# Kernel optimization log

Hardware: AMD Instinct MI355X
Metric: run time of the kernel (lower is better)

The kernel has to match this reference:

```python
import math
import jax, jax.numpy as jnp
from jax import lax
import numpy as np

D_MODEL = 2048
BATCH = 2
SEQ = 16384
DEPTH = 2

S5_WIDTH = D_MODEL // 4
S5_GROUP = 16
S5_GROUPS = S5_WIDTH // S5_GROUP
S5_STATE = 64
HEAD_DIM = 64
ATTN_HEADS = 8
ATTN_KV_HEADS = 2
ATTN_WIDTH = ATTN_HEADS * HEAD_DIM
IDX_HEADS = 4
IDX_DIM = 64
TOPK_MAX = 256
Q_BLOCK = 128
SSD_WIDTH = D_MODEL // 2
SSD_HEAD_DIM = 64
SSD_HEADS = SSD_WIDTH // SSD_HEAD_DIM
SSD_GROUPS = 2
SSD_STATE = 128
SSD_CONV = 4
SSD_CHUNK = 128
SSD_XBC = SSD_WIDTH + 2 * SSD_GROUPS * SSD_STATE
MEM_LEN = 256
MEM_HEADS = 4
MEM_WIDTH = MEM_HEADS * HEAD_DIM
N_BRANCH = 4
ROPE_THETA = 500000.0
ROPE_DIM = HEAD_DIM // 4
DEEPNORM_ALPHA = (2 * DEPTH) ** 0.25
DEEPNORM_BETA = (8 * DEPTH) ** -0.25
LN_EPS = 1e-5
RMS_EPS = 1e-5

SPLITS = (
    ('s5_u', S5_WIDTH), ('s5_z', S5_WIDTH),
    ('att_q', ATTN_WIDTH), ('att_k', ATTN_KV_HEADS * HEAD_DIM), ('att_v', ATTN_KV_HEADS * HEAD_DIM), ('att_z', ATTN_WIDTH),
    ('idx_q', IDX_HEADS * IDX_DIM), ('idx_k', IDX_DIM), ('idx_w', IDX_HEADS),
    ('ssd_z', SSD_WIDTH), ('ssd_xbc', SSD_XBC), ('ssd_dt', SSD_HEADS),
    ('mem_q', MEM_WIDTH), ('mem_z', MEM_WIDTH),
    ('gates', N_BRANCH * D_MODEL),
)
IN_WIDTH = sum(w for _, w in SPLITS)


def split_columns(h):
    offs = np.cumsum([w for _, w in SPLITS])[:-1].tolist()
    return dict(zip([n for n, _ in SPLITS], jnp.split(h, offs, axis=-1)))


def layer_norm(x, g, b):
    xf = x.astype(jnp.float32)
    mu = jnp.mean(xf, -1, keepdims=True)
    var = jnp.mean(jnp.square(xf - mu), -1, keepdims=True)
    return ((xf - mu) * lax.rsqrt(var + LN_EPS) * g + b).astype(x.dtype)


def partial_rope(x, pos):
    half = ROPE_DIM // 2
    inv = ROPE_THETA ** (-jnp.arange(half, dtype=jnp.float32) * 2.0 / ROPE_DIM)
    ang = pos.astype(jnp.float32)[:, :, None, None] * inv
    cos, sin = jnp.cos(ang), jnp.sin(ang)
    xr = x[..., :ROPE_DIM].astype(jnp.float32)
    x1, x2 = xr[..., :half], xr[..., half:]
    rot = jnp.concatenate([x1 * cos - x2 * sin, x2 * cos + x1 * sin], -1).astype(x.dtype)
    return jnp.concatenate([rot, x[..., ROPE_DIM:]], -1)


def _complex_affine_combine(e1, e2):
    a1r, a1i, b1r, b1i = e1
    a2r, a2i, b2r, b2i = e2
    ar = a2r * a1r - a2i * a1i
    ai = a2r * a1i + a2i * a1r
    br = a2r * b1r - a2i * b1i + b2r
    bi = a2r * b1i + a2i * b1r + b2i
    return (ar, ai, br, bi)


def s5_mixer(u, lam_re, lam_im, log_dt, b_re, b_im, c_re, c_im, d_skip, w_glu, b_glu):
    bsz, L, _ = u.shape
    f32 = jnp.float32
    uf = u.reshape(bsz, L, S5_GROUPS, S5_GROUP).astype(f32)
    dt = jnp.exp(log_dt.astype(f32))[:, None]
    lr, li = lam_re.astype(f32), lam_im.astype(f32)
    mag = jnp.exp(lr * dt)
    ar, ai = mag * jnp.cos(li * dt), mag * jnp.sin(li * dt)
    den = lr * lr + li * li
    nr, ni = ar - 1.0, ai
    fr, fi = (nr * lr + ni * li) / den, (ni * lr - nr * li) / den
    bbr = fr[..., None] * b_re - fi[..., None] * b_im
    bbi = fr[..., None] * b_im + fi[..., None] * b_re
    bu_r = jnp.einsum('blgh,gph->blgp', uf, bbr.astype(f32))
    bu_i = jnp.einsum('blgh,gph->blgp', uf, bbi.astype(f32))
    a_r = jnp.broadcast_to(ar, bu_r.shape)
    a_i = jnp.broadcast_to(ai, bu_r.shape)
    _, _, s_r, s_i = lax.associative_scan(_complex_affine_combine, (a_r, a_i, bu_r, bu_i), axis=1)
    y = (jnp.einsum('blgp,ghp->blgh', s_r, c_re.astype(f32))
         - jnp.einsum('blgp,ghp->blgh', s_i, c_im.astype(f32))
         + d_skip.astype(f32) * uf)
    y = jax.nn.gelu(y.reshape(bsz, L, S5_WIDTH))
    y = y * jax.nn.sigmoid(y @ w_glu.astype(f32) + b_glu.astype(f32))
    return y.astype(u.dtype)


def dsa_attention(q, k, v, qi, ki, wi):
    bsz, L = q.shape[:2]
    f32 = jnp.float32
    topk = min(TOPK_MAX, L // 4)
    nb = L // Q_BLOCK
    grp = ATTN_HEADS // ATTN_KV_HEADS
    key_pos = jnp.arange(L)
    kif = ki.astype(f32)

    def blockify(t):
        return jnp.moveaxis(t.reshape((bsz, nb, Q_BLOCK) + t.shape[2:]), 1, 0)

    def block(args):
        qb, qib, wib, start = args
        qpos = start + jnp.arange(Q_BLOCK)
        visible = key_pos[None, :] <= qpos[:, None]
        s = jax.nn.relu(jnp.einsum('bqhd,bsd->bqhs', qib.astype(f32), kif))
        score = jnp.einsum('bqhs,bqh->bqs', s, wib.astype(f32))
        score = jnp.where(visible[None], score, -jnp.inf)
        _, sel = lax.top_k(score, topk)
        valid = sel <= qpos[None, :, None]
        kg = jax.vmap(lambda kk, ii: kk[ii])(k, sel)
        vg = jax.vmap(lambda vv, ii: vv[ii])(v, sel)
        qg = qb.reshape(bsz, Q_BLOCK, ATTN_KV_HEADS, grp, HEAD_DIM)
        logits = jnp.einsum('bqgjd,bqkgd->bqgjk', qg, kg).astype(f32) * (HEAD_DIM ** -0.5)
        logits = jnp.where(valid[:, :, None, None, :], logits, -jnp.inf)
        p = jax.nn.softmax(logits, axis=-1).astype(vg.dtype)
        o = jnp.einsum('bqgjk,bqkgd->bqgjd', p, vg)
        return o.reshape(bsz, Q_BLOCK, ATTN_WIDTH)

    starts = jnp.arange(nb) * Q_BLOCK
    out = lax.map(block, (blockify(q), blockify(qi), blockify(wi), starts))
    return jnp.moveaxis(out, 0, 1).reshape(bsz, L, ATTN_WIDTH)


def causal_depthwise_conv(x, w, b):
    y = lax.conv_general_dilated(x, w[:, None, :].astype(x.dtype), window_strides=(1,),
                                 padding=[(SSD_CONV - 1, 0)], dimension_numbers=('NWC', 'WIO', 'NWC'),
                                 feature_group_count=x.shape[-1])
    return y + b


def ssd_mixer(z, xbc, dt_raw, conv_w, conv_b, dt_bias, a_log, d_skip, norm_g):
    bsz, L, _ = xbc.shape
    f32 = jnp.float32
    hpg = SSD_HEADS // SSD_GROUPS
    nc = L // SSD_CHUNK
    xbc = jax.nn.silu(causal_depthwise_conv(xbc, conv_w, conv_b))
    xs, bm, cm = jnp.split(xbc, [SSD_WIDTH, SSD_WIDTH + SSD_GROUPS * SSD_STATE], axis=-1)
    x5 = xs.reshape(bsz, nc, SSD_CHUNK, SSD_GROUPS, hpg, SSD_HEAD_DIM).astype(f32)
    bm = bm.reshape(bsz, nc, SSD_CHUNK, SSD_GROUPS, SSD_STATE).astype(f32)
    cm = cm.reshape(bsz, nc, SSD_CHUNK, SSD_GROUPS, SSD_STATE).astype(f32)
    dt = jax.nn.softplus(dt_raw.astype(f32) + dt_bias.astype(f32))
    dt = dt.reshape(bsz, nc, SSD_CHUNK, SSD_GROUPS, hpg)
    a = -jnp.exp(a_log.astype(f32)).reshape(SSD_GROUPS, hpg)
    acs = jnp.cumsum(jnp.moveaxis(dt * a, 2, -1), axis=-1)
    xdt = x5 * dt[..., None]
    idx = jnp.arange(SSD_CHUNK)
    causal = idx[:, None] >= idx[None, :]
    seg = acs[..., :, None] - acs[..., None, :]
    lmat = jnp.exp(jnp.where(causal, seg, -jnp.inf))
    cb = jnp.einsum('bclgn,bcsgn->bcgls', cm, bm)
    y_diag = jnp.einsum('bcgls,bcgjls,bcsgjp->bclgjp', cb, lmat, xdt)
    decay_states = jnp.exp(acs[..., -1:] - acs)
    states = jnp.einsum('bclgn,bcgjl,bclgjp->bcgjpn', bm, decay_states, xdt)
    chunk_decay = jnp.exp(acs[..., -1])

    def step(h, inp):
        st, dec = inp
        return h * dec[..., None, None] + st, h

    h0 = jnp.zeros_like(states[:, 0])
    _, prev = lax.scan(step, h0, (jnp.moveaxis(states, 1, 0), jnp.moveaxis(chunk_decay, 1, 0)))
    prev = jnp.moveaxis(prev, 0, 1)
    y_off = jnp.einsum('bclgn,bcgjpn,bcgjl->bclgjp', cm, prev, jnp.exp(acs))
    y = y_diag + y_off + x5 * d_skip.astype(f32).reshape(SSD_GROUPS, hpg)[..., None]
    y = y.reshape(bsz, L, SSD_WIDTH) * jax.nn.silu(z.astype(f32))
    yg = y.reshape(bsz, L, SSD_GROUPS, SSD_WIDTH // SSD_GROUPS)
    yg = yg * lax.rsqrt(jnp.mean(yg * yg, -1, keepdims=True) + RMS_EPS)
    return (yg.reshape(bsz, L, SSD_WIDTH) * norm_g.astype(f32)).astype(z.dtype)


def memory_attention(q, k, v):
    logits = jnp.einsum('blhd,bmhd->bhlm', q, k).astype(jnp.float32) * (HEAD_DIM ** -0.5)
    p = jax.nn.softmax(logits, axis=-1).astype(v.dtype)
    return jnp.einsum('bhlm,bmhd->blhd', p, v)


def nrm(k, shape, scale):
    return jax.random.normal(k, shape, jnp.float32) * scale


def setup_inputs(seed: int = 0) -> dict:
    key = jax.random.key(seed)
    ks = list(jax.random.split(key, 32))
    nd = DEPTH
    G, P, H = S5_GROUPS, S5_STATE, S5_GROUP
    x = nrm(ks[0], (BATCH, SEQ, D_MODEL), 1.0)
    mem = nrm(ks[1], (BATCH, MEM_LEN, D_MODEL), 1.0)
    positions = (jax.random.randint(ks[2], (BATCH, 1), 0, 4096) + jnp.arange(SEQ)[None, :]).astype(jnp.int32)
    w_in = nrm(ks[3], (nd, D_MODEL, IN_WIDTH), D_MODEL ** -0.5)
    b_gate = nrm(ks[4], (nd, N_BRANCH * D_MODEL), 0.02)
    s5_lam_re = -0.5 + nrm(ks[5], (nd, G, P), 0.01)
    s5_lam_im = math.pi * jnp.arange(P, dtype=jnp.float32) + nrm(ks[6], (nd, G, P), 0.01)
    s5_log_dt = jax.random.uniform(ks[7], (nd, G), jnp.float32, math.log(1e-3), math.log(1e-1))
    s5_b_re = nrm(ks[8], (nd, G, P, H), (2 * H) ** -0.5)
    s5_b_im = nrm(ks[9], (nd, G, P, H), (2 * H) ** -0.5)
    s5_c_re = nrm(ks[10], (nd, G, H, P), (2 * P) ** -0.5)
    s5_c_im = nrm(ks[11], (nd, G, H, P), (2 * P) ** -0.5)
    s5_d = nrm(ks[12], (nd, G, H), 1.0)
    s5_w_glu = nrm(ks[13], (nd, S5_WIDTH, S5_WIDTH), S5_WIDTH ** -0.5)
    s5_b_glu = nrm(ks[14], (nd, S5_WIDTH), 0.02)
    ssd_conv_w = nrm(ks[15], (nd, SSD_CONV, SSD_XBC), SSD_CONV ** -0.5)
# ... rest of the reference not shown
```

## Files before the change

### kernel.hip

```cpp
#include <hip/hip_runtime.h>
#include <hip/hip_cooperative_groups.h>
#include <cstdio>
#include <cmath>
namespace cg = cooperative_groups;

#ifndef MK_COOP
#define MK_COOP 1
#endif
#ifndef PROBE_MASK
#define PROBE_MASK 0
#endif

typedef unsigned short bf;
typedef short bf16x8 __attribute__((ext_vector_type(8)));
typedef float f32x16 __attribute__((ext_vector_type(16)));
typedef float f32x4 __attribute__((ext_vector_type(4)));

#define TT 32768
#define LSEQ 16384
#define DM 2048
#define INW 13908
#define PW 5760
#define C_S5U 0
#define C_S5Z 512
#define C_ATQ 1024
#define C_ATK 1536
#define C_ATV 1664
#define C_ATZ 1792
#define C_IDQ 2304
#define C_IDK 2560
#define C_IDW 2624
#define C_SSZ 2640
#define C_XBC 3664
#define C_SDT 5200
#define C_MEQ 5216
#define C_MEZ 5472
#define YW 2304
#define Y_S5 0
#define Y_ATT 512
#define Y_SSD 1024
#define Y_MEM 2048
#define CAP 480
#define HALF_LDS 77824

struct Params {
  const float *x, *mem; const int* pos;
  const float *w_in, *b_gate, *lam_re, *lam_im, *log_dt, *b_re, *b_im, *c_re, *c_im, *s5_d, *w_glu, *b_glu,
      *conv_w, *conv_b, *dt_bias, *a_log, *ssd_d, *norm_g, *mem_w_kv, *w_br_s5, *w_br_attn, *w_br_ssd, *w_br_mem,
      *w_out, *ln_g, *ln_b;
  float* out;
  bf *WinT, *WbrT, *WoutT, *WgluT, *WmemT, *memb, *xb, *P, *Y, *YG, *KIF, *MK, *MVT, *CM, *KVC, *GS;
  float *ST, *CS, *END, *CD, *SB, *SA;
  float inv[8];
};

__device__ __forceinline__ float ozero() { float z = 0.f; asm volatile("" : "+v"(z)); return z; }
__device__ __forceinline__ int otid_full() { int t = threadIdx.x; asm volatile("" : "+v"(t)); return t; }
__device__ __forceinline__ int otid() { return otid_full() & 255; }
#define HB (__builtin_amdgcn_readfirstlane(otid_full() >> 8))
#define VB ((int)blockIdx.x * 2 + HB)
#define G2 ((int)gridDim.x * 2)
__device__ __forceinline__ float bf2f(bf v) { return __uint_as_float(((unsigned)v) << 16); }
__device__ __forceinline__ float bflo(unsigned u) { return __uint_as_float(u << 16); }
__device__ __forceinline__ float bfhi(unsigned u) { return __uint_as_float(u & 0xFFFF0000u); }
__device__ __forceinline__ unsigned pk2(float lo, float hi) {
  unsigned r; asm("v_cvt_pk_bf16_f32 %0, %1, %2" : "=v"(r) : "v"(lo), "v"(hi)); return r;
}
__device__ __forceinline__ bf f2bf(float f) { return (bf)(pk2(f, 0.f) & 0xFFFFu); }
__device__ __forceinline__ float sigmoidf_(float x) { return 1.f / (1.f + __expf(-x)); }
__device__ __forceinline__ float siluf_(float x) { return x / (1.f + __expf(-x)); }
__device__ __forceinline__ float geluf_(float x) {
  float u = 0.7978845608028654f * (x + 0.044715f * x * x * x);
  float t = 1.f - 2.f / (1.f + __expf(2.f * u));
  return 0.5f * x * (1.f + t);
}
__device__ __forceinline__ f32x16 mfma32(bf16x8 a, bf16x8 b, f32x16 c) { return __builtin_amdgcn_mfma_f32_32x32x16_bf16(a, b, c, 0, 0, 0); }
__device__ __forceinline__ f32x4 mfma16(bf16x8 a, bf16x8 b, f32x4 c) { return __builtin_amdgcn_mfma_f32_16x16x32_bf16(a, b, c, 0, 0, 0); }

__device__ __forceinline__ bool tile_map(int L, int nMt, int nNt, int SM, int SN, int& tm, int& tn) {
  int per = SM * SN; int x = L & 7; int jj = L >> 3; int sl = jj / per; int j = jj - sl * per; int S = sl * 8 + x;
  int nSn = nNt / SN; int NS = (nMt / SM) * nSn;
  if (S >= NS) return false;
  int mg = S / nSn, ng = S - mg * nSn;
  tm = mg * SM + j / SN; tn = ng * SN + j % SN; return true;
}

typedef unsigned u32x4 __attribute__((ext_vector_type(4)));
struct GStage { u32x4 a0, a1, b0, b1; };
#define G_LOAD(S, ko) { S.a0 = *(const u32x4*)(ga + (ko)); S.a1 = *(const u32x4*)(ga + a64 + (ko)); S.b0 = *(const u32x4*)(gb + (ko)); S.b1 = *(const u32x4*)(gb + b64 + (ko)); }
#define G_WRITE(S, base) { *(u32x4*)(sA + (base) + woff) = S.a0; *(u32x4*)(sA + (base) + woff + 5120) = S.a1; *(u32x4*)(sB + (base) + woff) = S.b0; *(u32x4*)(sB + (base) + woff + 5120) = S.b1; }
#define G_ITER(kt, cur, S)                                                          \
  {                                                                                 \
    _Pragma("unroll") for (int ks = 0; ks < 2; ks++) {                              \
      bf16x8 a0 = *(const bf16x8*)(sA + (cur) + aoff + ks * 32);                    \
      bf16x8 a1 = *(const bf16x8*)(sA + (cur) + aoff + 2560 + ks * 32);             \
      bf16x8 b0 = *(const bf16x8*)(sB + (cur) + boff + ks * 32);                    \
      bf16x8 b1 = *(const bf16x8*)(sB + (cur) + boff + 2560 + ks * 32);             \
      acc[0][0] = mfma32(b0, a0, acc[0][0]);                                        \
      acc[0][1] = mfma32(b1, a0, acc[0][1]);                                        \
      acc[1][0] = mfma32(b0, a1, acc[1][0]);                                        \
      acc[1][1] = mfma32(b1, a1, acc[1][1]);                                        \
    }                                                                               \
    if ((kt) + 1 < nk) {                                                            \
      G_WRITE(S, 10240 - (cur))                                                     \
      if ((kt) + 1 + D < nk) G_LOAD(S, ((kt) + 1 + D) * 32)                         \
    }                                                                               \
    __syncthreads();                                                                \
  }
template <int D>
__device__ __forceinline__ void gemm_acc(const bf* __restrict__ A, int lda, const bf* __restrict__ Bt, int ldb, int K,
                                         f32x16 (&acc)[2][2], char* sm) {
  const int tid = otid(), lane = tid & 63, w = tid >> 6, wr = w >> 1, wc = w & 1, r32 = lane & 31, h5 = lane >> 5;
  const int lrow = tid >> 2, lch = tid & 3;
  const bf* ga = A + (size_t)lrow * lda + lch * 8;
  const bf* gb = Bt + (size_t)lrow * ldb + lch * 8;
  const size_t a64 = (size_t)64 * lda, b64 = (size_t)64 * ldb;
  const int nk = K >> 5;
  char* sA = sm; char* sB = sm + 20480;
  const int woff = lrow * 80 + lch * 16;
  const int aoff = (wr * 64 + r32) * 80 + h5 * 16, boff = (wc * 64 + r32) * 80 + h5 * 16;
  GStage S0, S1, S2, S3;
  G_LOAD(S0, 0) G_LOAD(S1, 32)
  if (D == 4) { G_LOAD(S2, 64) G_LOAD(S3, 96) }
  G_WRITE(S0, 0)
  if (D < nk) G_LOAD(S0, D * 32)
  __syncthreads();
// ... 96 lines not shown
  pm = fm + ((wgid % nig) % gsz); pn = (wgid % nig) / gsz; return true;
}

__device__ __forceinline__ void transpose_tile(const float* __restrict__ src, int R, int C, bf* __restrict__ dst, int ldd, int off, int tile, bf* sm) {
  const int tilesC = (C + 63) >> 6;
  const int tr = tile / tilesC, tc = tile - tr * tilesC;
  const int r0 = tr * 64, c0 = tc * 64;
  const int tid = otid();
#pragma unroll
  for (int i = 0; i < 4; i++) {
    int r = (tid >> 4) + 16 * i; int c = (tid & 15) * 4;
    const float zt_ = ozero(); float4 v = make_float4(zt_, zt_, zt_, zt_);
    if (c0 + c < C) v = *(const float4*)(src + (size_t)(r0 + r) * C + c0 + c);
    sm[(c + 0) * 66 + r] = f2bf(v.x); sm[(c + 1) * 66 + r] = f2bf(v.y);
    sm[(c + 2) * 66 + r] = f2bf(v.z); sm[(c + 3) * 66 + r] = f2bf(v.w);
  }
  __syncthreads();
  {
    int c = tid >> 2, ch = (tid & 3) * 16;
    if (c0 + c < C) {
      unsigned wv[8];
#pragma unroll
      for (int k = 0; k < 8; k++) wv[k] = *(const unsigned*)(sm + c * 66 + ch + 2 * k);
      bf* d = dst + (size_t)(c0 + c) * ldd + off + r0 + ch;
      *(uint4*)d = make_uint4(wv[0], wv[1], wv[2], wv[3]);
      *(uint4*)(d + 8) = make_uint4(wv[4], wv[5], wv[6], wv[7]);
    }
  }
  __syncthreads();
}

__device__ __forceinline__ bool try_tr(int& t, const float* src, int R, int C, bf* dst, int ldd, int off, bf* sm) {
  int nt = (R >> 6) * ((C + 63) >> 6);
  if (t < nt) { transpose_tile(src, R, C, dst, ldd, off, t, sm); return true; }
  t -= nt; return false;
}

__device__ __forceinline__ void phase0(const Params& p, char* smc) {
  bf* sm = (bf*)(smc + HB * HALF_LDS);
  const int perLayer = 32 * 218 + 256 + 256 + 512 + 128 + 1024 + 64 + 256;
  for (int task = VB; task < 2 * perLayer; task += G2) {
    int layer = task / perLayer; int t = task - layer * perLayer;
    bf* WbrL = p.WbrT + (size_t)layer * 2048 * YW;
    if (try_tr(t, p.w_in + (size_t)layer * DM * INW, 2048, INW, p.WinT + (size_t)layer * INW * 2048, 2048, 0, sm)) continue;
    if (try_tr(t, p.w_br_s5 + (size_t)layer * 512 * 2048, 512, 2048, WbrL, YW, 0, sm)) continue;
    if (try_tr(t, p.w_br_attn + (size_t)layer * 512 * 2048, 512, 2048, WbrL, YW, 512, sm)) continue;
    if (try_tr(t, p.w_br_ssd + (size_t)layer * 1024 * 2048, 1024, 2048, WbrL, YW, 1024, sm)) continue;
    if (try_tr(t, p.w_br_mem + (size_t)layer * 256 * 2048, 256, 2048, WbrL, YW, 2048, sm)) continue;
    if (try_tr(t, p.w_out + (size_t)layer * 2048 * 2048, 2048, 2048, p.WoutT + (size_t)layer * 2048 * 2048, 2048, 0, sm)) continue;
    if (try_tr(t, p.w_glu + (size_t)layer * 512 * 512, 512, 512, p.WgluT + (size_t)layer * 512 * 512, 512, 0, sm)) continue;
    if (try_tr(t, p.mem_w_kv + (size_t)layer * 2048 * 512, 2048, 512, p.WmemT + (size_t)layer * 512 * 2048, 2048, 0, sm)) continue;
  }
  const size_t gtid = (size_t)blockIdx.x * 512 + otid_full(), gstr = (size_t)gridDim.x * 512;
  for (size_t i = gtid; i < (size_t)TT * DM / 8; i += gstr) {
    float4 a = *(const float4*)(p.x + i * 8), b = *(const float4*)(p.x + i * 8 + 4);
    *(uint4*)(p.xb + i * 8) = make_uint4(pk2(a.x, a.y), pk2(a.z, a.w), pk2(b.x, b.y), pk2(b.z, b.w));
  }
  for (size_t i = gtid; i < (size_t)512 * DM / 8; i += gstr) {
    float4 a = *(const float4*)(p.mem + i * 8), b = *(const float4*)(p.mem + i * 8 + 4);
    *(uint4*)(p.memb + i * 8) = make_uint4(pk2(a.x, a.y), pk2(a.z, a.w), pk2(b.x, b.y), pk2(b.z, b.w));
  }
  for (size_t i = gtid; i < (size_t)TT; i += gstr) {
    const float ps = (float)p.pos[i];
#pragma unroll
    for (int j = 0; j < 8; j++) {
      float ang = ps * p.inv[j];
      float s, c; sincosf(ang, &s, &c);
      p.CS[i * 16 + j] = c; p.CS[i * 16 + 8 + j] = s;
    }
  }
  for (size_t i = gtid; i < 2 * 32 * 64; i += gstr) {
    int pp = (int)(i & 63), g = (int)((i >> 6) & 31), layer = (int)(i >> 11);
    float dt = expf(p.log_dt[layer * 32 + g]);
    float lr = p.lam_re[i], li = p.lam_im[i];
    float mag = expf(lr * dt);
    float sn, cs; sincosf(li * dt, &sn, &cs);
    float ar = mag * cs, ai = mag * sn;
    float den = lr * lr + li * li;
    float nr = ar - 1.f, ni = ai;
    float fr = (nr * lr + ni * li) / den, fi = (ni * lr - nr * li) / den;
    float* sb = p.SB + i * 32;
    const float* bre = p.b_re + i * 16; const float* bim = p.b_im + i * 16;
    for (int h = 0; h < 16; h++) {
      float br = bre[h], bi = bim[h];
      sb[h] = fr * br - fi * bi; sb[16 + h] = fr * bi + fi * br;
    }
    float pr = ar, pi = ai;
    for (int k = 0; k < 7; k++) { float nr2 = pr * pr - pi * pi, ni2 = 2.f * pr * pi; pr = nr2; pi = ni2; }
    p.SA[i * 4 + 0] = ar; p.SA[i * 4 + 1] = ai; p.SA[i * 4 + 2] = pr; p.SA[i * 4 + 3] = pi;
    for (int h = 0; h < 16; h++) {
      size_t ci = ((size_t)(layer * 32 + g) * 16 + h);
      p.CM[ci * 128 + pp] = f2bf(p.c_re[ci * 64 + pp]);
      p.CM[ci * 128 + 64 + pp] = f2bf(-p.c_im[ci * 64 + pp]);
    }
  }
}

__device__ __forceinline__ void phaseA(const Params& p, int layer) {
  const int tidf = otid_full();
  const int wid = __builtin_amdgcn_readfirstlane(tidf >> 6), lane = tidf & 63, wr = wid >> 2, wc = wid & 3, fr = lane & 15, fq = lane >> 4;
  const bf* Wl = p.WinT + (size_t)layer * INW * 2048;
  const int nA = 128 * 23;
  const int total = nA + (layer == 0 ? 8 : 0);
  for (int L = blockIdx.x; L < total; L += gridDim.x) {
    f32x4 acc[2][2][4][2]; ZERO_ACC8(acc);
    if (L < nA) {
      int pm, pn; tile_order(L, 128, 23, pm, pn);
      const int brow = pm * 256, bcol = pn * 256;
      gemm256(p.xb, 2048, Wl, 2048, 2048, brow, bcol, acc);
#pragma unroll
      for (int ai = 0; ai < 2; ai++)
#pragma unroll
        for (int m = 0; m < 4; m++) {
          const int tok = brow + ai * 128 + wr * 64 + m * 16 + fr;
#pragma unroll
          for (int bj = 0; bj < 2; bj++)
#pragma unroll
            for (int n = 0; n < 2; n++) {
              const int cb = bcol + bj * 128 + wc * 32 + n * 16;
              f32x4 v = acc[ai][bj][m][n];
              if (n == 0 && (wc & 1) == 0 && ((cb >= C_ATQ && cb < C_ATV) || (cb >= C_IDQ && cb < C_IDW))) {
                f32x4 cs = *(const f32x4*)(p.CS + (size_t)tok * 16 + 4 * (fq & 1));
                f32x4 sn = *(const f32x4*)(p.CS + (size_t)tok * 16 + 8 + 4 * (fq & 1));
#pragma unroll
                for (int e = 0; e < 4; e++) {
                  float o = __shfl_xor(v[e], 32);
                  v[e] = (fq < 2) ? (v[e] * cs[e] - o * sn[e]) : (v[e] * cs[e] + o * sn[e]);
                }
              }
              const int nn = cb + fq * 4;
              if (nn < 5716) {
                const int dn = nn + (nn >= 2628 ? 12 : 0);
                uint2 pv = make_uint2(pk2(v[0], v[1]), pk2(v[2], v[3]));
                *(uint2*)(p.P + (size_t)tok * PW + dn) = pv;
                if (nn >= C_IDK && nn < C_IDW) {
                  const int d = nn - C_IDK; const int b = tok >> 14, li = tok & 16383;
                  size_t o = ((((size_t)(b * 512 + (li >> 5)) * 4 + (d >> 4)) * 64 + ((d >> 3) & 1) * 32 + (li & 31)) * 8) + (d & 7);
                  *(uint2*)(p.KIF + o) = pv;
                }
                if (nn >= C_ATK && nn < C_ATZ) *(uint2*)(p.KVC + (size_t)tok * 256 + (nn - C_ATK)) = pv;
              }
            }
        }
    } else {
      const int t8 = L - nA; const int ly = t8 >> 2, tm = (t8 >> 1) & 1, tn = t8 & 1;
      gemm256(p.memb, 2048, p.WmemT + (size_t)ly * 512 * 2048, 2048, 2048, tm * 256, tn * 256, acc);
#pragma unroll
      for (int ai = 0; ai < 2; ai++)
#pragma unroll
        for (int m = 0; m < 4; m++) {
          const int row = tm * 256 + ai * 128 + wr * 64 + m * 16 + fr; const int b = row >> 8, mm = row & 255;
#pragma unroll
          for (int bj = 0; bj < 2; bj++)
#pragma unroll
            for (int n = 0; n < 2; n++)
#pragma unroll
              for (int e = 0; e < 4; e++) {
                const int nn = tn * 256 + bj * 128 + wc * 32 + n * 16 + fq * 4 + e; const float v = acc[ai][bj][m][n][e];
                if (nn < 256) { int h = nn >> 6, d = nn & 63; p.MK[((((size_t)ly * 2 + b) * 4 + h) * 256 + mm) * 64 + d] = f2bf(v); }
                else { int h = (nn - 256) >> 6, d = nn & 63; p.MVT[((((size_t)ly * 2 + b) * 4 + h) * 64 + d) * 256 + mm] = f2bf(v); }
              }
        }
    }
  }
}

__device__ __forceinline__ float softplusf_(float x) { return x > 15.f ? x : log1pf(__expf(x)); }

__device__ __forceinline__ void ssd_dt_acs(const Params& p, int layer, size_t tok0, int gg, float* sAcs, float* sDt) {
  const int tid = otid(), lane = tid & 63, w = tid >> 6;
#pragma unroll
  for (int k = 0; k < 2; k++) {
    const int hh = 2 * w + k, hd = gg * 8 + hh;
    const float bias = p.dt_bias[layer * 16 + hd], a = -__expf(p.a_log[layer * 16 + hd]);
    const int l0 = 2 * lane;
    float d0 = softplusf_(bf2f(p.P[(tok0 + l0) * PW + C_SDT + hd]) + bias);
    float d1 = softplusf_(bf2f(p.P[(tok0 + l0 + 1) * PW + C_SDT + hd]) + bias);
    float s0 = d0 * a, s1 = s0 + d1 * a;
    float xs = s1;
#pragma unroll
    for (int off = 1; off < 64; off <<= 1) { float v = __shfl_up(xs, off); if (lane >= off) xs += v; }
    float ex = xs - s1;
    sAcs[l0 * 8 + hh] = ex + s0; sAcs[(l0 + 1) * 8 + hh] = ex + s1;
    sDt[l0 * 8 + hh] = d0; sDt[(l0 + 1) * 8 + hh] = d1;
  }
}

struct Conv2 { float w0[4], w1[4], b0, b1, h0[3], h1[3]; };
__device__ __forceinline__ void conv_init(const Params& p, int layer, size_t tokb, int l, int ch, Conv2& c) {
  const float* cw = p.conv_w + (size_t)layer * 4 * 1536 + ch;
#pragma unroll
  for (int k = 0; k < 4; k++) { c.w0[k] = cw[k * 1536]; c.w1[k] = cw[k * 1536 + 1]; }
  c.b0 = p.conv_b[layer * 1536 + ch]; c.b1 = p.conv_b[layer * 1536 + ch + 1];
#pragma unroll
  for (int k = 0; k < 3; k++) {
    int ll = l - 3 + k; unsigned u = 0;
    if (ll >= 0) u = *(const unsigned*)(p.P + (tokb + ll) * PW + C_XBC + ch);
    c.h0[k] = bflo(u); c.h1[k] = bfhi(u);
  }
}
__device__ __forceinline__ void conv_step(const Params& p, size_t tokb, int l, int ch, Conv2& c, float& o0, float& o1) {
  unsigned u = *(const unsigned*)(p.P + (tokb + l) * PW + C_XBC + ch);
  float x0 = bflo(u), x1 = bfhi(u);
  float a0 = c.b0 + c.w0[0] * c.h0[0] + c.w0[1] * c.h0[1] + c.w0[2] * c.h0[2] + c.w0[3] * x0;
  float a1 = c.b1 + c.w1[0] * c.h1[0] + c.w1[1] * c.h1[1] + c.w1[2] * c.h1[2] + c.w1[3] * x1;
  c.h0[0] = c.h0[1]; c.h0[1] = c.h0[2]; c.h0[2] = x0;
  c.h1[0] = c.h1[1]; c.h1[1] = c.h1[2]; c.h1[2] = x1;
  o0 = siluf_(a0); o1 = siluf_(a1);
}

__device__ __forceinline__ void conv_val(unsigned u, Conv2& c, float& o0, float& o1) {
  float x0 = bflo(u), x1 = bfhi(u);
  float a0 = c.b0 + c.w0[0] * c.h0[0] + c.w0[1] * c.h0[1] + c.w0[2] * c.h0[2] + c.w0[3] * x0;
  float a1 = c.b1 + c.w1[0] * c.h1[0] + c.w1[1] * c.h1[1] + c.w1[2] * c.h1[2] + c.w1[3] * x1;
  c.h0[0] = c.h0[1]; c.h0[1] = c.h0[2]; c.h0[2] = x0;
  c.h1[0] = c.h1[1]; c.h1[1] = c.h1[2]; c.h1[2] = x1;
  o0 = siluf_(a0); o1 = siluf_(a1);
}
#define CONV_PRELOAD(raw, N, lfirst, nrows, ch)                                                           \
  unsigned raw[N];                                                                                        \
// ... 48 lines not shown
    f32x16 acc[2];
#pragma unroll
    for (int r = 0; r < 16; r++) { const float z_ = ozero(); acc[0][r] = z_; acc[1][r] = z_; }
#pragma unroll
    for (int ks = 0; ks < 8; ks++) {
      bf16x8 bfr = *(const bf16x8*)(sBT + (32 * w + r32) * 136 + ks * 16 + 8 * h5);
      bf16x8 x0 = *(const bf16x8*)(sXT + (r32) * 136 + ks * 16 + 8 * h5);
      bf16x8 x1 = *(const bf16x8*)(sXT + (32 + r32) * 136 + ks * 16 + 8 * h5);
      acc[0] = mfma32(x0, bfr, acc[0]);
      acc[1] = mfma32(x1, bfr, acc[1]);
    }
    float* st = p.ST + ((size_t)(b * 128 + c) * 16 + hd) * 64 * 128;
#pragma unroll
    for (int pi = 0; pi < 2; pi++)
#pragma unroll
      for (int r = 0; r < 16; r++) {
        int pp = 32 * pi + 8 * (r >> 2) + 4 * h5 + (r & 3);
        st[pp * 128 + 32 * w + r32] = acc[pi][r];
      }
  }
}

__device__ __forceinline__ void ssd_statepass(const Params& p, int task) {
  const int idx = task * 256 + otid();
  const int b = idx >> 15, e4 = idx & 32767;
  const int hd = e4 >> 11;
  const float zc_ = ozero(); float4 carry = make_float4(zc_, zc_, zc_, zc_);
  float* base = p.ST + (size_t)b * 128 * 131072 + (size_t)e4 * 4;
  const float* cd = p.CD + (size_t)b * 128 * 16 + hd;
  for (int c0 = 0; c0 < 128; c0 += 4) {
    float4 v[4]; float d[4];
#pragma unroll
    for (int k = 0; k < 4; k++) { v[k] = *(const float4*)(base + (size_t)(c0 + k) * 131072); d[k] = cd[(c0 + k) * 16]; }
#pragma unroll
    for (int k = 0; k < 4; k++) {
      *(float4*)(base + (size_t)(c0 + k) * 131072) = carry;
      carry.x = carry.x * d[k] + v[k].x; carry.y = carry.y * d[k] + v[k].y;
      carry.z = carry.z * d[k] + v[k].z; carry.w = carry.w * d[k] + v[k].w;
    }
  }
}

__device__ __forceinline__ void ssd_pass2(const Params& p, int layer, int task, char* sm) {
  const int tid = otid(), lane = tid & 63, w = tid >> 6, r32 = lane & 31, h5 = lane >> 5;
  const int lh = task & 1, gg = (task >> 1) & 1, c = (task >> 2) & 127, b = task >> 9;
  const size_t tokb = (size_t)b * LSEQ; const int lc0 = c * 128; const size_t tok0 = tokb + lc0;
  float* sAcs = (float*)sm; float* sDt = (float*)(sm + 4096);
  bf* sC = (bf*)(sm + 8192); bf* sB = (bf*)(sm + 25600); bf* sM = (bf*)(sm + 25600); bf* sXT = (bf*)(sm + 43008);
  float* sSsq = (float*)(sm + 60416);
  const int wr = w >> 1, wc = w & 1;
  const int nS = 64 * (lh + 1);
  __syncthreads();
  ssd_dt_acs(p, layer, tok0, gg, sAcs, sDt);
  if (tid < 64) sSsq[tid] = 0.f;
  {
    const int cp = tid & 63, tg = tid >> 6;
    {
      const int ch = 1280 + gg * 128 + 2 * cp;
      const int lst = 64 * lh + tg * 16;
      Conv2 cv; conv_init(p, layer, tokb, lc0 + lst, ch, cv);
      CONV_PRELOAD(raw, 16, lc0 + lst, 16, ch)
#pragma unroll
      for (int k = 0; k < 16; k++) {
        const int l = lst + k;
        float a0, a1; conv_val(raw[k], cv, a0, a1);
        *(unsigned*)(sC + (l - 64 * lh) * 136 + 2 * cp) = pk2(a0, a1);
      }
    }
    {
      const int ch = 1024 + gg * 128 + 2 * cp;
      const int per = nS >> 2; const int lst = tg * per;
      Conv2 cv; conv_init(p, layer, tokb, lc0 + lst, ch, cv);
      CONV_PRELOAD(raw, 32, lc0 + lst, per, ch)
#pragma unroll
      for (int k = 0; k < 32; k++) {
        if (k < per) {
          const int l = lst + k;
          float a0, a1; conv_val(raw[k], cv, a0, a1);
          *(unsigned*)(sB + l * 136 + 2 * cp) = pk2(a0, a1);
        }
      }
    }
  }
  __syncthreads();
  f32x16 cb[2];
#pragma unroll
  for (int r = 0; r < 16; r++) { const float z_ = ozero(); cb[0][r] = z_; cb[1][r] = z_; }
  if (64 * wc < nS) {
#pragma unroll
    for (int ks = 0; ks < 8; ks++) {
      bf16x8 af = *(const bf16x8*)(sC + (32 * wr + r32) * 136 + ks * 16 + 8 * h5);
      bf16x8 b0 = *(const bf16x8*)(sB + (64 * wc + r32) * 136 + ks * 16 + 8 * h5);
      bf16x8 b1 = *(const bf16x8*)(sB + (64 * wc + 32 + r32) * 136 + ks * 16 + 8 * h5);
      cb[0] = mfma32(af, b0, cb[0]);
      cb[1] = mfma32(af, b1, cb[1]);
    }
  }
  __syncthreads();
  const int wc2 = w & 1;
  for (int hh = 0; hh < 8; hh++) {
    const int hd = gg * 8 + hh;
    if (hh) __syncthreads();
    bf16x8 pfr[8];
    {
      const float* pv = p.ST + (((size_t)(b * 128 + c) * 16 + hd) * 64 + 32 * wc2 + r32) * 128 + 8 * h5;
#pragma unroll
      for (int ks = 0; ks < 8; ks++) {
        float4 u0 = *(const float4*)(pv + ks * 16), u1 = *(const float4*)(pv + ks * 16 + 4);
        unsigned q0 = pk2(u0.x, u0.y), q1 = pk2(u0.z, u0.w), q2 = pk2(u1.x, u1.y), q3 = pk2(u1.z, u1.w);
        pfr[ks][0] = (short)(q0 & 0xFFFF); pfr[ks][1] = (short)(q0 >> 16); pfr[ks][2] = (short)(q1 & 0xFFFF); pfr[ks][3] = (short)(q1 >> 16);
        pfr[ks][4] = (short)(q2 & 0xFFFF); pfr[ks][5] = (short)(q2 >> 16); pfr[ks][6] = (short)(q3 & 0xFFFF); pfr[ks][7] = (short)(q3 >> 16);
      }
    }
    {
      const float dsk = p.ssd_d[layer * 16 + hd];
#pragma unroll
      for (int j = 0; j < 2; j++) {
        const int s = 64 * wc + 32 * j + r32;
        if (s < nS) {
          const float as = sAcs[s * 8 + hh];
#pragma unroll
          for (int r = 0; r < 16; r++) {
            const int lp = 32 * wr + 8 * (r >> 2) + 4 * h5 + (r & 3); const int l = 64 * lh + lp;
            float v = 0.f;
            if (s <= l) v = cb[j][r] * __expf(sAcs[l * 8 + hh] - as);
            if (s == l) v += dsk / sDt[l * 8 + hh];
            sM[lp * 136 + s] = f2bf(v);
          }
        }
      }
    }
    {
      const int cp = tid & 31, tg = tid >> 5; const int ch = gg * 512 + hh * 64 + 2 * cp;
      const int per = nS >> 3; const int lst = tg * per;
      Conv2 cv; conv_init(p, layer, tokb, lc0 + lst, ch, cv);
      CONV_PRELOAD(raw, 16, lc0 + lst, per, ch)
#pragma unroll
      for (int k = 0; k < 16; k += 2) {
        if (k >= per) break;
        const int l = lst + k;
        float a0, a1, b0, b1;
        conv_val(raw[k], cv, a0, a1);
        conv_val(raw[k + 1], cv, b0, b1);
        float sa = sDt[l * 8 + hh], sb = sDt[(l + 1) * 8 + hh];
        *(unsigned*)(sXT + (2 * cp) * 136 + l) = pk2(a0 * sa, b0 * sb);
        *(unsigned*)(sXT + (2 * cp + 1) * 136 + l) = pk2(a1 * sa, b1 * sb);
      }
    }
    __syncthreads();
    f32x16 yd, yo;
#pragma unroll
    for (int r = 0; r < 16; r++) { const float z_ = ozero(); yd[r] = z_; yo[r] = z_; }
    const int nks = nS >> 4;
    for (int ks = 0; ks < nks; ks++) {
      bf16x8 xf = *(const bf16x8*)(sXT + (32 * wc2 + r32) * 136 + ks * 16 + 8 * h5);
      bf16x8 mf = *(const bf16x8*)(sM + (32 * wr + r32) * 136 + ks * 16 + 8 * h5);
      yd = mfma32(xf, mf, yd);
    }
    {
#pragma unroll
      for (int ks = 0; ks < 8; ks++) {
        bf16x8 cf = *(const bf16x8*)(sC + (32 * wr + r32) * 136 + ks * 16 + 8 * h5);
        yo = mfma32(pfr[ks], cf, yo);
      }
    }
    {
      const int lp = 32 * wr + r32; const int l = 64 * lh + lp; const size_t tok = tok0 + l;
      const float eo = __expf(sAcs[l * 8 + hh]);
      float ss = 0.f;
#pragma unroll
      for (int q = 0; q < 4; q++) {
        const int pp = 32 * wc2 + 8 * q + 4 * h5;
        uint2 zz = *(const uint2*)(p.P + tok * PW + C_SSZ + hd * 64 + pp);
        float v0 = (yd[4 * q] + eo * yo[4 * q]) * siluf_(bflo(zz.x));
        float v1 = (yd[4 * q + 1] + eo * yo[4 * q + 1]) * siluf_(bfhi(zz.x));
        float v2 = (yd[4 * q + 2] + eo * yo[4 * q + 2]) * siluf_(bflo(zz.y));
        float v3 = (yd[4 * q + 3] + eo * yo[4 * q + 3]) * siluf_(bfhi(zz.y));
        ss += v0 * v0 + v1 * v1 + v2 * v2 + v3 * v3;
        *(uint2*)(p.Y + tok * YW + Y_SSD + hd * 64 + pp) = make_uint2(pk2(v0, v1), pk2(v2, v3));
      }
      atomicAdd(&sSsq[lp], ss);
    }
  }
  __syncthreads();
  {
    const int lp = tid >> 2, part = tid & 3; const size_t tok = tok0 + 64 * lh + lp;
    const float rs = rsqrtf(sSsq[lp] * (1.f / 512.f) + 1e-5f);
    bf* yp = p.Y + tok * YW + Y_SSD + gg * 512 + part * 128;
    const float* ng = p.norm_g + layer * 1024 + gg * 512 + part * 128;
#pragma unroll 4
    for (int i = 0; i < 16; i++) {
      uint4 u = *(const uint4*)(yp + i * 8);
      float4 g0 = *(const float4*)(ng + i * 8), g1 = *(const float4*)(ng + i * 8 + 4);
      u.x = pk2(bflo(u.x) * rs * g0.x, bfhi(u.x) * rs * g0.y);
      u.y = pk2(bflo(u.y) * rs * g0.z, bfhi(u.y) * rs * g0.w);
      u.z = pk2(bflo(u.z) * rs * g1.x, bfhi(u.z) * rs * g1.y);
      u.w = pk2(bflo(u.w) * rs * g1.z, bfhi(u.w) * rs * g1.w);
      *(uint4*)(yp + i * 8) = u;
    }
  }
}

__device__ __forceinline__ void s5_load_u(const Params& p, size_t tok, int g, float* dst) {
  const uint4* src = (const uint4*)(p.P + tok * PW + C_S5U + g * 16);
  uint4 a = src[0], b = src[1];
  *(float4*)(dst + 0) = make_float4(bflo(a.x), bfhi(a.x), bflo(a.y), bfhi(a.y));
  *(float4*)(dst + 4) = make_float4(bflo(a.z), bfhi(a.z), bflo(a.w), bfhi(a.w));
  *(float4*)(dst + 8) = make_float4(bflo(b.x), bfhi(b.x), bflo(b.y), bfhi(b.y));
  *(float4*)(dst + 12) = make_float4(bflo(b.z), bfhi(b.z), bflo(b.w), bfhi(b.w));
}
typedef float f32x2 __attribute__((ext_vector_type(2)));
#define S5_STEP(uu)                                                                     \
  {                                                                                     \
    float4 u0 = *(const float4*)((uu)), u1 = *(const float4*)((uu) + 4), u2 = *(const float4*)((uu) + 8), u3 = *(const float4*)((uu) + 12); \
    f32x2 bb = B2[0] * (f32x2){u0.x, u0.x};                                             \
    bb = B2[1] * (f32x2){u0.y, u0.y} + bb; bb = B2[2] * (f32x2){u0.z, u0.z} + bb; bb = B2[3] * (f32x2){u0.w, u0.w} + bb;     \
    bb = B2[4] * (f32x2){u1.x, u1.x} + bb; bb = B2[5] * (f32x2){u1.y, u1.y} + bb; bb = B2[6] * (f32x2){u1.z, u1.z} + bb; bb = B2[7] * (f32x2){u1.w, u1.w} + bb; \
    bb = B2[8] * (f32x2){u2.x, u2.x} + bb; bb = B2[9] * (f32x2){u2.y, u2.y} + bb; bb = B2[10] * (f32x2){u2.z, u2.z} + bb; bb = B2[11] * (f32x2){u2.w, u2.w} + bb; \
    bb = B2[12] * (f32x2){u3.x, u3.x} + bb; bb = B2[13] * (f32x2){u3.y, u3.y} + bb; bb = B2[14] * (f32x2){u3.z, u3.z} + bb; bb = B2[15] * (f32x2){u3.w, u3.w} + bb; \
    float nr_ = ar * sr - ai * si + bb.x; float ni_ = ar * si + ai * sr + bb.y; sr = nr_; si = ni_; \
  }

__device__ __forceinline__ void s5_pass1(const Params& p, int layer, int task, char* sm) {
  const int tid = otid(), lane = tid & 63, w = tid >> 6;
  const int gq = task & 7, c = (task >> 3) & 127, b = task >> 10;
  const int g = gq * 4 + w;
  const size_t tok0 = (size_t)b * LSEQ + c * 128;
  float* sU = (float*)(sm + w * 8192);
  __syncthreads();
  s5_load_u(p, tok0 + lane, g, sU + lane * 16);
  s5_load_u(p, tok0 + 64 + lane, g, sU + (64 + lane) * 16);
  const size_t pi = ((size_t)(layer * 32 + g)) * 64 + lane;
  f32x2 B2[16];
#pragma unroll
  for (int h = 0; h < 16; h++) { B2[h].x = p.SB[pi * 32 + h]; B2[h].y = p.SB[pi * 32 + 16 + h]; }
  const float ar = p.SA[pi * 4], ai = p.SA[pi * 4 + 1];
  float sr = 0.f, si = 0.f;
  __builtin_amdgcn_wave_barrier();
  for (int l = 0; l < 128; l++) S5_STEP(sU + l * 16)
  *(float2*)(p.END + (((size_t)(b * 128 + c) * 32 + g) * 64 + lane) * 2) = make_float2(sr, si);
}

__device__ __forceinline__ void s5_carry(const Params& p, int layer, int task) {
  const int idx = task * 256 + otid();
  const int b = idx >> 11, gp = idx & 2047;
  const size_t pi = (size_t)layer * 2048 + gp;
  const float a128r = p.SA[pi * 4 + 2], a128i = p.SA[pi * 4 + 3];
  float sr = ozero(), si = ozero();
  float2* e = (float2*)p.END + (size_t)b * 128 * 2048 + gp;
  for (int c0 = 0; c0 < 128; c0 += 4) {
    float2 v[4];
#pragma unroll
    for (int k = 0; k < 4; k++) v[k] = e[(size_t)(c0 + k) * 2048];
#pragma unroll
    for (int k = 0; k < 4; k++) {
      e[(size_t)(c0 + k) * 2048] = make_float2(sr, si);
      float nr = a128r * sr - a128i * si + v[k].x, ni = a128r * si + a128i * sr + v[k].y; sr = nr; si = ni;
    }
  }
}

__device__ __forceinline__ void s5_pass2(const Params& p, int layer, int task, char* sm) {
  const int tid = otid(), lane = tid & 63, w = tid >> 6;
  const int c = task & 127, b = task >> 7;
  const size_t tok0 = (size_t)b * LSEQ + c * 128;
  float* sU = (float*)(sm + w * 10752); bf* sS = (bf*)(sm + w * 10752 + 2048);
  __syncthreads();
  for (int gi = 0; gi < 8; gi++) {
    const int g = w * 8 + gi;
    const size_t pi = ((size_t)(layer * 32 + g)) * 64 + lane;
    f32x2 B2[16];
#pragma unroll
    for (int h = 0; h < 16; h++) { B2[h].x = p.SB[pi * 32 + h]; B2[h].y = p.SB[pi * 32 + 16 + h]; }
    const float ar = p.SA[pi * 4], ai = p.SA[pi * 4 + 1];
    float2 s0 = *(const float2*)(p.END + (((size_t)(b * 128 + c) * 32 + g) * 64 + lane) * 2);
    float sr = s0.x, si = s0.y;
    bf16x8 cf[4];
    {
      const bf* cm = p.CM + (((size_t)(layer * 32 + g)) * 16 + (lane & 15)) * 128 + 8 * (lane >> 4);
#pragma unroll
      for (int ks = 0; ks < 4; ks++) cf[ks] = *(const bf16x8*)(cm + ks * 32);
    }
    const float dsk = p.s5_d[(layer * 32 + g) * 16 + (lane & 15)];
    for (int sub = 0; sub < 4; sub++) {
      __builtin_amdgcn_wave_barrier();
      if (lane < 32) s5_load_u(p, tok0 + sub * 32 + lane, g, sU + lane * 16);
      __builtin_amdgcn_wave_barrier();
      for (int l = 0; l < 32; l++) {
        S5_STEP(sU + l * 16)
        sS[l * 136 + lane] = f2bf(sr); sS[l * 136 + 64 + lane] = f2bf(si);
      }
      __builtin_amdgcn_wave_barrier();
#pragma unroll
      for (int mb = 0; mb < 2; mb++) {
        const float z_ = ozero(); f32x4 acc = {z_, z_, z_, z_};
#pragma unroll
        for (int ks = 0; ks < 4; ks++) {
          bf16x8 af = *(const bf16x8*)(sS + (16 * mb + (lane & 15)) * 136 + ks * 32 + 8 * (lane >> 4));
          acc = mfma16(af, cf[ks], acc);
        }
#pragma unroll
        for (int r = 0; r < 4; r++) {
          const int l = 16 * mb + 4 * (lane >> 4) + r;
          float y = acc[r] + dsk * sU[l * 16 + (lane & 15)];
          p.YG[(tok0 + sub * 32 + l) * 512 + g * 16 + (lane & 15)] = f2bf(geluf_(y));
        }
      }
    }
  }
  __syncthreads();
  const int wr = w >> 1, wc = w & 1, r32 = lane & 31, h5 = lane >> 5;
  for (int tn = 0; tn < 4; tn++) {
    f32x16 acc[2][2]; ZERO_ACC(acc);
    gemm_acc<4>(p.YG + tok0 * 512, 512, p.WgluT + ((size_t)layer * 512 + tn * 128) * 512, 512, 512, acc, sm);
#pragma unroll
    for (int i = 0; i < 2; i++) {
      const size_t tok = tok0 + wr * 64 + i * 32 + r32;
#pragma unroll
      for (int j = 0; j < 2; j++)
#pragma unroll
        for (int q = 0; q < 4; q++) {
          const int n = tn * 128 + wc * 64 + j * 32 + q * 8 + h5 * 4;
          float4 bg = *(const float4*)(p.b_glu + layer * 512 + n);
          uint2 yy = *(const uint2*)(p.YG + tok * 512 + n);
          uint2 zz = *(const uint2*)(p.P + tok * PW + C_S5Z + n);
          float o0 = bflo(yy.x) * sigmoidf_(acc[i][j][4 * q] + bg.x) * siluf_(bflo(zz.x));
          float o1 = bfhi(yy.x) * sigmoidf_(acc[i][j][4 * q + 1] + bg.y) * siluf_(bfhi(zz.x));
          float o2 = bflo(yy.y) * sigmoidf_(acc[i][j][4 * q + 2] + bg.z) * siluf_(bflo(zz.y));
          float o3 = bfhi(yy.y) * sigmoidf_(acc[i][j][4 * q + 3] + bg.w) * siluf_(bfhi(zz.y));
          *(uint2*)(p.Y + tok * YW + Y_S5 + n) = make_uint2(pk2(o0, o1), pk2(o2, o3));
        }
    }
  }
}

__device__ __forceinline__ void mem_attn(const Params& p, int layer, int task) {
  const int tid = otid(), lane = tid & 63, h = tid >> 6;
  const int n16 = lane & 15, kq = lane >> 4;
  const size_t tok0 = (size_t)task * 16; const int b = (int)(tok0 >> 14);
// ... 571 lines not shown
```

Measured before the change: 10.30 ms.

## Apply assorted micro-optimizations: fast reciprocals, prefetching, unrolled casts, atomic-free sums

Switches the bf16 pack to a compiler builtin and replaces divisions in sigmoid, silu, gelu and the SSD diagonal with hardware reciprocal. Unrolls the x-to-bf16 conversion four-wide so more loads are in flight, and prefetches the next S5 input tile into registers while the current one is scanned. The SSD RMS-norm sum-of-squares now writes per-lane partials and reduces them without shared-memory atomics. A sched barrier and opaque-register trick are added in the projection epilogue, and softplus uses fast log with a small-value series. Approximate reciprocals and the softplus change slightly alter numerics.

```diff
diff --git a/kernel.hip b/kernel.hip
--- a/kernel.hip
+++ b/kernel.hip
@@ -63,15 +63,18 @@
 __device__ __forceinline__ float bf2f(bf v) { return __uint_as_float(((unsigned)v) << 16); }
 __device__ __forceinline__ float bflo(unsigned u) { return __uint_as_float(u << 16); }
 __device__ __forceinline__ float bfhi(unsigned u) { return __uint_as_float(u & 0xFFFF0000u); }
+typedef float f32x2p_t __attribute__((ext_vector_type(2)));
+typedef __bf16 bf16x2p_t __attribute__((ext_vector_type(2)));
 __device__ __forceinline__ unsigned pk2(float lo, float hi) {
-  unsigned r; asm("v_cvt_pk_bf16_f32 %0, %1, %2" : "=v"(r) : "v"(lo), "v"(hi)); return r;
+  f32x2p_t v = {lo, hi};
+  return __builtin_bit_cast(unsigned, __builtin_convertvector(v, bf16x2p_t));
 }
 __device__ __forceinline__ bf f2bf(float f) { return (bf)(pk2(f, 0.f) & 0xFFFFu); }
-__device__ __forceinline__ float sigmoidf_(float x) { return 1.f / (1.f + __expf(-x)); }
-__device__ __forceinline__ float siluf_(float x) { return x / (1.f + __expf(-x)); }
+__device__ __forceinline__ float sigmoidf_(float x) { return __builtin_amdgcn_rcpf(1.f + __expf(-x)); }
+__device__ __forceinline__ float siluf_(float x) { return x * __builtin_amdgcn_rcpf(1.f + __expf(-x)); }
 __device__ __forceinline__ float geluf_(float x) {
   float u = 0.7978845608028654f * (x + 0.044715f * x * x * x);
-  float t = 1.f - 2.f / (1.f + __expf(2.f * u));
+  float t = 1.f - 2.f * __builtin_amdgcn_rcpf(1.f + __expf(2.f * u));
   return 0.5f * x * (1.f + t);
 }
 __device__ __forceinline__ f32x16 mfma32(bf16x8 a, bf16x8 b, f32x16 c) { return __builtin_amdgcn_mfma_f32_32x32x16_bf16(a, b, c, 0, 0, 0); }
@@ -274,9 +277,19 @@
     if (try_tr(t, p.mem_w_kv + (size_t)layer * 2048 * 512, 2048, 512, p.WmemT + (size_t)layer * 512 * 2048, 2048, 0, sm)) continue;
   }
   const size_t gtid = (size_t)blockIdx.x * 512 + otid_full(), gstr = (size_t)gridDim.x * 512;
-  for (size_t i = gtid; i < (size_t)TT * DM / 8; i += gstr) {
-    float4 a = *(const float4*)(p.x + i * 8), b = *(const float4*)(p.x + i * 8 + 4);
-    *(uint4*)(p.xb + i * 8) = make_uint4(pk2(a.x, a.y), pk2(a.z, a.w), pk2(b.x, b.y), pk2(b.z, b.w));
+  for (size_t i0 = gtid; i0 < (size_t)TT * DM / 8; i0 += 4 * gstr) {
+    float4 a[4], b[4];
+#pragma unroll
+    for (int k = 0; k < 4; k++) {
+      const size_t i = i0 + k * gstr;
+      if (i < (size_t)TT * DM / 8) { a[k] = *(const float4*)(p.x + i * 8); b[k] = *(const float4*)(p.x + i * 8 + 4); }
+    }
+#pragma unroll
+    for (int k = 0; k < 4; k++) {
+      const size_t i = i0 + k * gstr;
+      if (i < (size_t)TT * DM / 8)
+        *(uint4*)(p.xb + i * 8) = make_uint4(pk2(a[k].x, a[k].y), pk2(a[k].z, a[k].w), pk2(b[k].x, b[k].y), pk2(b[k].z, b[k].w));
+    }
   }
   for (size_t i = gtid; i < (size_t)512 * DM / 8; i += gstr) {
     float4 a = *(const float4*)(p.mem + i * 8), b = *(const float4*)(p.mem + i * 8 + 4);
@@ -330,11 +343,13 @@
       int pm, pn; tile_order(L, 128, 23, pm, pn);
       const int brow = pm * 256, bcol = pn * 256;
       gemm256(p.xb, 2048, Wl, 2048, 2048, brow, bcol, acc);
+      int fr_o = fr; asm volatile("" : "+v"(fr_o));
 #pragma unroll
       for (int ai = 0; ai < 2; ai++)
 #pragma unroll
         for (int m = 0; m < 4; m++) {
-          const int tok = brow + ai * 128 + wr * 64 + m * 16 + fr;
+          __builtin_amdgcn_sched_barrier(0);
+          const int tok = brow + ai * 128 + wr * 64 + m * 16 + fr_o;
 #pragma unroll
           for (int bj = 0; bj < 2; bj++)
 #pragma unroll
@@ -387,7 +402,11 @@
   }
 }
 
-__device__ __forceinline__ float softplusf_(float x) { return x > 15.f ? x : log1pf(__expf(x)); }
+__device__ __forceinline__ float softplusf_(float x) {
+  const float e = __expf(x);
+  const float sp = (e < 0.01f) ? e * (1.f - 0.5f * e) : __logf(1.f + e);
+  return x > 15.f ? x : sp;
+}
 
 __device__ __forceinline__ void ssd_dt_acs(const Params& p, int layer, size_t tok0, int gg, float* sAcs, float* sDt) {
   const int tid = otid(), lane = tid & 63, w = tid >> 6;
@@ -542,7 +561,6 @@
   const int nS = 64 * (lh + 1);
   __syncthreads();
   ssd_dt_acs(p, layer, tok0, gg, sAcs, sDt);
-  if (tid < 64) sSsq[tid] = 0.f;
   {
     const int cp = tid & 63, tg = tid >> 6;
     {
@@ -614,7 +632,7 @@
             const int lp = 32 * wr + 8 * (r >> 2) + 4 * h5 + (r & 3); const int l = 64 * lh + lp;
             float v = 0.f;
             if (s <= l) v = cb[j][r] * __expf(sAcs[l * 8 + hh] - as);
-            if (s == l) v += dsk / sDt[l * 8 + hh];
+            if (s == l) v += dsk * __builtin_amdgcn_rcpf(sDt[l * 8 + hh]);
             sM[lp * 136 + s] = f2bf(v);
           }
         }
@@ -669,13 +687,16 @@
         ss += v0 * v0 + v1 * v1 + v2 * v2 + v3 * v3;
         *(uint2*)(p.Y + tok * YW + Y_SSD + hd * 64 + pp) = make_uint2(pk2(v0, v1), pk2(v2, v3));
       }
-      atomicAdd(&sSsq[lp], ss);
+      sSsq[lp * 32 + hh * 4 + wc2 * 2 + h5] = ss;
     }
   }
   __syncthreads();
   {
     const int lp = tid >> 2, part = tid & 3; const size_t tok = tok0 + 64 * lh + lp;
-    const float rs = rsqrtf(sSsq[lp] * (1.f / 512.f) + 1e-5f);
+    float tot = 0.f;
+#pragma unroll
+    for (int k = 0; k < 32; k += 4) { float4 v4 = *(const float4*)(sSsq + lp * 32 + k); tot += (v4.x + v4.y) + (v4.z + v4.w); }
+    const float rs = rsqrtf(tot * (1.f / 512.f) + 1e-5f);
     bf* yp = p.Y + tok * YW + Y_SSD + gg * 512 + part * 128;
     const float* ng = p.norm_g + layer * 1024 + gg * 512 + part * 128;
 #pragma unroll 4
@@ -691,6 +712,16 @@
   }
 }
 
+__device__ __forceinline__ void s5_ld_u(const Params& p, size_t tok, int g, uint4& a, uint4& b) {
+  const uint4* src = (const uint4*)(p.P + tok * PW + C_S5U + g * 16);
+  a = src[0]; b = src[1];
+}
+__device__ __forceinline__ void s5_st_u(float* dst, const uint4 a, const uint4 b) {
+  *(float4*)(dst + 0) = make_float4(bflo(a.x), bfhi(a.x), bflo(a.y), bfhi(a.y));
+  *(float4*)(dst + 4) = make_float4(bflo(a.z), bfhi(a.z), bflo(a.w), bfhi(a.w));
+  *(float4*)(dst + 8) = make_float4(bflo(b.x), bfhi(b.x), bflo(b.y), bfhi(b.y));
+  *(float4*)(dst + 12) = make_float4(bflo(b.z), bfhi(b.z), bflo(b.w), bfhi(b.w));
+}
 __device__ __forceinline__ void s5_load_u(const Params& p, size_t tok, int g, float* dst) {
   const uint4* src = (const uint4*)(p.P + tok * PW + C_S5U + g * 16);
   uint4 a = src[0], b = src[1];
@@ -756,6 +787,8 @@
   const size_t tok0 = (size_t)b * LSEQ + c * 128;
   float* sU = (float*)(sm + w * 10752); bf* sS = (bf*)(sm + w * 10752 + 2048);
   __syncthreads();
+  uint4 ua, ub;
+  s5_ld_u(p, tok0 + (lane & 31), w * 8, ua, ub);
   for (int gi = 0; gi < 8; gi++) {
     const int g = w * 8 + gi;
     const size_t pi = ((size_t)(layer * 32 + g)) * 64 + lane;
@@ -774,7 +807,11 @@
     const float dsk = p.s5_d[(layer * 32 + g) * 16 + (lane & 15)];
     for (int sub = 0; sub < 4; sub++) {
       __builtin_amdgcn_wave_barrier();
-      if (lane < 32) s5_load_u(p, tok0 + sub * 32 + lane, g, sU + lane * 16);
+      if (lane < 32) s5_st_u(sU + lane * 16, ua, ub);
+      {
+        const int nsub = (sub + 1) & 3; const int ng = g + (sub == 3 ? 1 : 0);
+        if (sub < 3 || gi < 7) s5_ld_u(p, tok0 + nsub * 32 + (lane & 31), ng, ua, ub);
+      }
       __builtin_amdgcn_wave_barrier();
       for (int l = 0; l < 32; l++) {
         S5_STEP(sU + l * 16)
```

Measured after the change: 9.931 ms. -3.6%, faster.
